# Kernel tuning notes

Measured on AMD Instinct MI355X. Metric: run time of the kernel, lower is better.

Reference implementation:

```python
"""Hybrid decoder trunk: 2 layers of parallel head groups (differential attention | causal multi-scale pooling) + SwiGLU FFN.

Inputs:
  x          (BATCH, SEQ, D_MODEL)            residual-stream input
  norm1_g    (DEPTH, D_MODEL)                 pre-mixer RMSNorm gains
  w_in       (DEPTH, D_MODEL, IN_WIDTH)       single combined input projection [q | k | v | pool]
  lam_qk     (DEPTH, 4, DIFF_HEAD_DIM)        lambda re-parameterisation vectors (q1, k1, q2, k2)
  subln_g    (DEPTH, DIFF_V_DIM)              per-head RMSNorm gain of differential attention
  pool_w     (DEPTH, N_POOL_GROUPS, C, C)     per-group linear map of the pooling mixer
  pool_scale (DEPTH, POOL_WIDTH)              per-channel scale of the pooling mixer
  w_out      (DEPTH, MIX_WIDTH, D_MODEL)      single output projection over concatenated head groups
  norm2_g    (DEPTH, D_MODEL)                 pre-FFN RMSNorm gains
  w_gate, w_up (DEPTH, D_MODEL, D_FF); w_down (DEPTH, D_FF, D_MODEL)  SwiGLU FFN
  final_g    (D_MODEL,)                       final RMSNorm gain
Output: (BATCH, SEQ, D_MODEL)
"""
import math
import jax, jax.numpy as jnp
from jax import lax

D_MODEL = 1024
BATCH = 8
SEQ = 2048
DEPTH = 2

MIX_WIDTH = D_MODEL
ATTN_WIDTH = MIX_WIDTH // 2
POOL_WIDTH = MIX_WIDTH - ATTN_WIDTH
N_DIFF_HEADS = 4
DIFF_HEAD_DIM = ATTN_WIDTH // N_DIFF_HEADS // 2
DIFF_V_DIM = 2 * DIFF_HEAD_DIM
POOL_WINDOWS = (2, 4, 8, 16)
N_POOL_GROUPS = len(POOL_WINDOWS)
POOL_GROUP_DIM = POOL_WIDTH // N_POOL_GROUPS
IN_WIDTH = 3 * ATTN_WIDTH + POOL_WIDTH
FF_MULTIPLE = 256
D_FF = ((8 * D_MODEL + 3 * FF_MULTIPLE - 1) // (3 * FF_MULTIPLE)) * FF_MULTIPLE
Q_BLOCK = 128
NORM_EPS = 1e-5


def rms_norm(x, g):
    xf = x.astype(jnp.float32)
    y = xf * lax.rsqrt(jnp.mean(xf * xf, axis=-1, keepdims=True) + NORM_EPS)
    return (y * g.astype(jnp.float32)).astype(x.dtype)


def lambda_init(layer):
    return 0.8 - 0.6 * math.exp(-0.3 * layer)


def diff_attention(q, k, v, lam):
    """q, k: (B, S, H, 2, d); v: (B, S, H, 2d); lam: scalar f32.
    Causal (softmax(q1 k1^T) - lam * softmax(q2 k2^T)) v, swept over 128-query blocks
    against the causal key prefix. Returns (B, S, H, 2d)."""
    seq = q.shape[1]
    scale = DIFF_HEAD_DIM ** -0.5
    q1 = jnp.transpose(q[:, :, :, 0, :], (0, 2, 1, 3)) * scale
    q2 = jnp.transpose(q[:, :, :, 1, :], (0, 2, 1, 3)) * scale
    k1 = jnp.transpose(k[:, :, :, 0, :], (0, 2, 1, 3))
    k2 = jnp.transpose(k[:, :, :, 1, :], (0, 2, 1, 3))
    vh = jnp.transpose(v, (0, 2, 1, 3)).astype(jnp.float32)
    outs = []
    for blk in range(seq // Q_BLOCK):
        start = blk * Q_BLOCK
        end = start + Q_BLOCK
        mask = jnp.arange(end)[None, :] <= (start + jnp.arange(Q_BLOCK))[:, None]
        s1 = jnp.einsum('bhqd,bhkd->bhqk', q1[:, :, start:end], k1[:, :, :end]).astype(jnp.float32)
        s2 = jnp.einsum('bhqd,bhkd->bhqk', q2[:, :, start:end], k2[:, :, :end]).astype(jnp.float32)
        s1 = jnp.where(mask, s1, -jnp.inf)
        s2 = jnp.where(mask, s2, -jnp.inf)
        attn = jax.nn.softmax(s1, axis=-1) - lam * jax.nn.softmax(s2, axis=-1)
        outs.append(jnp.einsum('bhqk,bhkv->bhqv', attn, vh[:, :, :end]))
    o = jnp.concatenate(outs, axis=2)
    return jnp.transpose(o, (0, 2, 1, 3)).astype(v.dtype)


def causal_multiscale_pool(u, pool_w, pool_scale):
    """u: (B, S, POOL_WIDTH). Group g: trailing mean over POOL_WINDOWS[g] positions
    (cumulative-sum form, count clipped at the sequence start) minus the token,
    then per-group linear map; finally per-channel scale."""
    seq = u.shape[1]
    pos_count = (jnp.arange(seq) + 1)[None, :, None]
    ys = []
    for g, w in enumerate(POOL_WINDOWS):
        ug = u[..., g * POOL_GROUP_DIM:(g + 1) * POOL_GROUP_DIM].astype(jnp.float32)
        cs = jnp.cumsum(ug, axis=1)
        prev = jnp.pad(cs, ((0, 0), (w, 0), (0, 0)))[:, :seq]
        count = jnp.minimum(pos_count, w).astype(jnp.float32)
        resid = (cs - prev) / count - ug
        ys.append(jnp.einsum('bsc,cd->bsd', resid, pool_w[g].astype(jnp.float32)))
    y = jnp.concatenate(ys, axis=-1) * pool_scale.astype(jnp.float32)
    return y.astype(u.dtype)


def setup_inputs(seed: int = 0) -> dict:
    key = jax.random.key(seed)
    ks = jax.random.split(key, 14)
    f32 = jnp.float32
    def nrm(k, shape, fan_in):
        return jax.random.normal(k, shape, f32) * (fan_in ** -0.5)
    def gain(k, shape):
        return 1.0 + 0.02 * jax.random.normal(k, shape, f32)
    return {
        "x": jax.random.normal(ks[0], (BATCH, SEQ, D_MODEL), f32),
        "norm1_g": gain(ks[1], (DEPTH, D_MODEL)),
        "w_in": nrm(ks[2], (DEPTH, D_MODEL, IN_WIDTH), D_MODEL),
        "lam_qk": 0.1 * jax.random.normal(ks[3], (DEPTH, 4, DIFF_HEAD_DIM), f32),
        "subln_g": gain(ks[4], (DEPTH, DIFF_V_DIM)),
        "pool_w": nrm(ks[5], (DEPTH, N_POOL_GROUPS, POOL_GROUP_DIM, POOL_GROUP_DIM), POOL_GROUP_DIM),
        "pool_scale": gain(ks[6], (DEPTH, POOL_WIDTH)),
        "w_out": nrm(ks[7], (DEPTH, MIX_WIDTH, D_MODEL), MIX_WIDTH),
        "norm2_g": gain(ks[8], (DEPTH, D_MODEL)),
        "w_gate": nrm(ks[9], (DEPTH, D_MODEL, D_FF), D_MODEL),
        "w_up": nrm(ks[10], (DEPTH, D_MODEL, D_FF), D_MODEL),
        "w_down": nrm(ks[11], (DEPTH, D_FF, D_MODEL), D_FF),
        "final_g": gain(ks[12], (D_MODEL,)),
    }


def reference(x, norm1_g, w_in, lam_qk, subln_g, pool_w, pool_scale, w_out,
              norm2_g, w_gate, w_up, w_down, final_g):
    bsz, seq, _ = x.shape
    for layer in range(DEPTH):
        lam0 = lambda_init(layer)
        h = rms_norm(x, norm1_g[layer])
        proj = jnp.einsum('bsd,de->bse', h, w_in[layer])
        q = proj[..., :ATTN_WIDTH].reshape(bsz, seq, N_DIFF_HEADS, 2, DIFF_HEAD_DIM)
        k = proj[..., ATTN_WIDTH:2 * ATTN_WIDTH].reshape(bsz, seq, N_DIFF_HEADS, 2, DIFF_HEAD_DIM)
        v = proj[..., 2 * ATTN_WIDTH:3 * ATTN_WIDTH].reshape(bsz, seq, N_DIFF_HEADS, DIFF_V_DIM)
        u = proj[..., 3 * ATTN_WIDTH:]
        lq = lam_qk[layer].astype(jnp.float32)
        lam = (jnp.exp(jnp.sum(lq[0] * lq[1])) - jnp.exp(jnp.sum(lq[2] * lq[3])) + lam0)
        a = diff_attention(q, k, v, lam)
        a = (rms_norm(a, subln_g[layer]) * (1.0 - lam0)).reshape(bsz, seq, ATTN_WIDTH)
        p = causal_multiscale_pool(u, pool_w[layer], pool_scale[layer])
        mixed = jnp.concatenate([a, p], axis=-1)
        x = x + jnp.einsum('bse,ed->bsd', mixed, w_out[layer])
        h2 = rms_norm(x, norm2_g[layer])
        gate = jnp.einsum('bsd,df->bsf', h2, w_gate[layer])
        up = jnp.einsum('bsd,df->bsf', h2, w_up[layer])
        x = x + jnp.einsum('bsf,fd->bsd', jax.nn.silu(gate) * up, w_down[layer])
    return rms_norm(x, final_g)
```

## Files before the change

### kernel.hip

```cpp
#include <hip/hip_runtime.h>
#include <cstdio>
#include <cstdint>
#include <cmath>

constexpr int BATCH = 8, SEQ = 2048, DM = 1024, DEPTH = 2, M = BATCH * SEQ;
constexpr int NH = 4, DV = 128, ATTW = 512, INW = 2048, DFF = 2816, NGU = 2 * DFF;
constexpr float EPS = 1e-5f;
constexpr float C2 = 0.125f * 1.4426950408889634f;
constexpr float LAM0_0 = 0.2f, LAM0_1 = 0.35550906759096926f;
constexpr int NSSQ = 16;

#define MK_ONE_LAUNCH 1
#define MK_NAIVE_MASK 0u
namespace pg8 {
#define PG8_LAS __attribute__((address_space(3)))
typedef unsigned short bf16_t;
typedef short bf16x8 __attribute__((ext_vector_type(8)));
typedef float f32x4 __attribute__((ext_vector_type(4)));
typedef unsigned u32x4 __attribute__((ext_vector_type(4)));
constexpr int BM = 256, BK = 64, HALF = 128, HTB = HALF * BK * 2  , STAGE_BYTES = 8 * HTB, NXCD = 8, WGM = 8;

__host__ __device__ __forceinline__ int lds_byte(int r, int c) { const int st = (r >> 4) * 2 + (c >> 5), rr = r & 15, cc = c & 31, ob = rr * 64 + cc * 2; return st * 1024 + (ob ^ (((ob >> 9) & 1) << 5)); }
__host__ __device__ __forceinline__ void stage_rc(int b, int& R, int& C) { const int st = b / 1024, sb = b % 1024, swz = sb ^ (((sb >> 9) & 1) << 5); R = (st >> 1) * 16 + swz / 64; C = (st & 1) * 32 + (swz % 64) / 2; }
__host__ __device__ __forceinline__ int perm32(int rho) { const int n = rho >> 4, i = rho & 15; return 8 * (i >> 2) + 4 * n + (i & 3); }
// ... 184 lines not shown
#pragma unroll
                    for (int n = 0; n < 2; ++n) acc[a][b][m][n] = (f32x4){0.f, 0.f, 0.f, 0.f};
        cur = nxt; cA = nA; cB = nB; ++ui;
        if constexpr (ALIGN_EPI) { if (wr == 1) PG8_BAR; }
    }
    PG8_WAIT_V(0);
    if constexpr (!ALIGN_EPI) { if (wr == 0) PG8_BAR; }
    PG8_BAR;
    if constexpr (Epi::AFTER_DRAIN) { E.fused(acc, cur, wr, wc, fr, fq, lds, wid, lane); S.done(cur); }
#undef PG8_SA
#undef PG8_SB
#undef PG8_STAGE
#undef PG8_LDA
#undef PG8_LDB
#undef PG8_MMA
#undef PG8_WAIT_V
#undef PG8_WAIT_L
#undef PG8_BAR
#undef PG8_SCHED
}
}
namespace dattn {
typedef unsigned short bf16_t;
typedef short bf16x8 __attribute__((ext_vector_type(8)));
typedef short s16x4 __attribute__((ext_vector_type(4)));
typedef float f32x16 __attribute__((ext_vector_type(16)));
typedef float f32x4 __attribute__((ext_vector_type(4)));
typedef unsigned u32x4 __attribute__((ext_vector_type(4)));
typedef short v4i16_t __attribute__((ext_vector_type(4)));
#define DA_LAS __attribute__((address_space(3)))
typedef DA_LAS const char* lds_cptr;
constexpr int QB = 128, KVBLK = 64, PITCH = INW, NSLOT = 3, SLOTB = 16384;
constexpr int LDS_K = 0, LDS_V = NSLOT * SLOTB, LDS_WS = 2 * NSLOT * SLOTB, LDS_BYTES = LDS_WS + 8 * 256;
constexpr int LDS_XCH = 0;
constexpr float THR = 6.0f;
__device__ __forceinline__ int crow(int r, int hi) { return (r & 3) + 8 * (r >> 2) + 4 * hi; }
__device__ __forceinline__ void glds16(const void* gsrc, unsigned lds_dst) { unsigned keep;
    asm volatile("s_mov_b32 %0, m0\n\ts_mov_b32 m0, %2\n\ts_nop 0\n\tglobal_load_lds_dwordx4 %1, off\n\ts_mov_b32 m0, %0" : "=&s"(keep) : "v"(gsrc), "s"(lds_dst) : "memory"); }
typedef float f32x2_t __attribute__((ext_vector_type(2))); typedef __bf16 bf16x2_t __attribute__((ext_vector_type(2)));
__device__ __forceinline__ unsigned cvtpk_s(float lo, float hi) { f32x2_t v = {lo, hi}; bf16x2_t b = __builtin_convertvector(v, bf16x2_t); return __builtin_bit_cast(unsigned, b); }
__device__ __forceinline__ s16x4 vtr(lds_cptr p) { return __builtin_bit_cast(s16x4, __builtin_amdgcn_ds_read_tr16_b64_v4i16((DA_LAS v4i16_t*)p)); }
#define DA_WAIT_BAR(N) asm volatile("s_waitcnt vmcnt(" #N ") lgkmcnt(0)\n\ts_barrier" ::: "memory")
#define DA_MFMA(a, b, c) __builtin_amdgcn_mfma_f32_32x32x16_bf16(a, b, c, 0, 0, 0)

__device__ __forceinline__ void attn_unit(int b, int h, int qb, const bf16_t* PROJ, bf16_t* MIX, float lam, const float* sg, float oml0, char* shm) {
    int tid_o = threadIdx.x; asm volatile("" : "+v"(tid_o));
    const int tid = tid_o, lane = tid & 63, r32 = lane & 31, hi = lane >> 5;
    const int wid = __builtin_amdgcn_readfirstlane(tid >> 6), c = wid >> 2, wq = wid & 3;
    const long rowbase = (long)b * SEQ; const int q0 = qb * QB;
    const bf16_t* Qw = PROJ + (rowbase + q0 + wq * 32) * PITCH + h * 128 + c * 64;
    const bf16_t* Kh = PROJ + rowbase * PITCH + ATTW + h * 128;
    const bf16_t* Vh = PROJ + rowbase * PITCH + 2 * ATTW + h * 128;
    const unsigned lds0 = (unsigned)(uintptr_t)shm;
    const lds_cptr shm3 = (lds_cptr)shm;
    DA_LAS float* wsf = (DA_LAS float*)(shm3 + LDS_WS) + wid * 64;
    const bf16_t* ksrc = Kh + (long)lane * PITCH + wid * 8;
    const bf16_t* vsrc = Vh + (long)(16 * (wid & 3) + (lane >> 2)) * PITCH + (wid >> 2) * 32 + (lane & 3) * 8;
    const unsigned kdst = lds0 + LDS_K + wid * 1024, vdst = lds0 + LDS_V + wid * 1024;
#define DA_RFL(x) ((unsigned)__builtin_amdgcn_readfirstlane((int)(x)))
#define DA_DMA_TILE(t, slot) do { const long go_ = (long)(t) * KVBLK * PITCH; const unsigned so_ = (unsigned)(slot); \
        glds16(ksrc + go_, DA_RFL(kdst + so_)); glds16(ksrc + go_ + 64, DA_RFL(kdst + so_ + 8192)); \
        glds16(vsrc + go_, DA_RFL(vdst + so_)); glds16(vsrc + go_ + 64, DA_RFL(vdst + so_ + 8192)); } while (0)
    const int NT = 2 * (qb + 1);
    DA_DMA_TILE(0, 0); DA_DMA_TILE(1, SLOTB);
    bf16x8 qr[4];
#pragma unroll
    for (int d0 = 0; d0 < 4; ++d0) qr[d0] = *(const bf16x8*)(Qw + (long)r32 * PITCH + d0 * 16 + hi * 8);
    float m = -1e30f, l = 0.f;
    f32x16 o[4];
#pragma unroll
    for (int i = 0; i < 4; ++i) o[i] = f32x16{};
    int s_cur = 0, s_nxt = SLOTB, s_free = 2 * SLOTB;
    const lds_cptr kp0 = shm3 + LDS_K + c * 8192 + hi * 1024 + r32 * 16;
    const lds_cptr vp0 = shm3 + LDS_V + ((lane >> 4) & 1) * 32 + (lane & 3) * 8 + (4 * hi + ((lane & 15) >> 2)) * 64;
    const int qrel = wq * 32 + r32;
    for (int t = 0; t < NT; ++t) {
        if (t + 1 < NT) { DA_WAIT_BAR(4); } else { DA_WAIT_BAR(0); }
        if (t + 2 < NT) DA_DMA_TILE(t + 2, s_free);
        f32x16 p0 = f32x16{}, p1 = f32x16{};
        { const lds_cptr kp = kp0 + s_cur;
#pragma unroll
          for (int d0 = 0; d0 < 4; ++d0) { const bf16x8 b0 = *(const DA_LAS bf16x8*)(kp + d0 * 2048), b1 = *(const DA_LAS bf16x8*)(kp + d0 * 2048 + 512);
              p0 = DA_MFMA(b0, qr[d0], p0); p1 = DA_MFMA(b1, qr[d0], p1); } }
        if (t >= NT - 2) { const int kb = 64 * (t - (NT - 2)) + 4 * hi;
#pragma unroll
            for (int r = 0; r < 16; ++r) { const int kv = kb + (r & 3) + 8 * (r >> 2); if (kv > qrel) p0[r] = -INFINITY; if (kv + 32 > qrel) p1[r] = -INFINITY; } }
        float rm = fmaxf(p0[0], p1[0]);
#pragma unroll
        for (int r = 1; r < 16; ++r) rm = fmaxf(rm, fmaxf(p0[r], p1[r]));
        { auto rr = __builtin_amdgcn_permlane32_swap(__float_as_uint(rm), __float_as_uint(rm), false, false); rm = fmaxf(__uint_as_float(rr[0]), __uint_as_float(rr[1])); }
        if (__any(rm > m + THR)) {
            const float mn = fmaxf(m, rm), f = __builtin_amdgcn_exp2f(m - mn); m = mn; l *= f;
            if (hi == 0) wsf[r32] = f;
#pragma unroll
            for (int r = 0; r < 16; ++r) { const float fr_ = wsf[crow(r, hi)];
#pragma unroll
                for (int db = 0; db < 4; ++db) o[db][r] *= fr_; }
        }
        float sacc = 0.f;
#pragma unroll
        for (int r = 0; r < 16; ++r) { p0[r] = __builtin_amdgcn_exp2f(p0[r] - m); p1[r] = __builtin_amdgcn_exp2f(p1[r] - m); sacc += p0[r] + p1[r]; }
        l += sacc;
        u32x4 pw[4];
#pragma unroll
        for (int i = 0; i < 4; ++i) { pw[0][i] = cvtpk_s(p0[2 * i], p0[2 * i + 1]); pw[1][i] = cvtpk_s(p0[8 + 2 * i], p0[9 + 2 * i]); pw[2][i] = cvtpk_s(p1[2 * i], p1[2 * i + 1]); pw[3][i] = cvtpk_s(p1[8 + 2 * i], p1[9 + 2 * i]); }
        { const lds_cptr vp = vp0 + s_cur;
#pragma unroll
          for (int db = 0; db < 4; ++db)
#pragma unroll
              for (int ks = 0; ks < 4; ++ks) { const s16x4 lo = vtr(vp + db * 4096 + ks * 1024), hv = vtr(vp + db * 4096 + ks * 1024 + 512);
                  const bf16x8 vf = (bf16x8){lo[0], lo[1], lo[2], lo[3], hv[0], hv[1], hv[2], hv[3]};
                  o[db] = DA_MFMA(__builtin_bit_cast(bf16x8, pw[ks]), vf, o[db]); } }
        { const int tmp = s_cur; s_cur = s_nxt; s_nxt = s_free; s_free = tmp; }
    }
    { auto rr = __builtin_amdgcn_permlane32_swap(__float_as_uint(l), __float_as_uint(l), false, false); l = __uint_as_float(rr[0]) + __uint_as_float(rr[1]); }
    if (hi == 0) wsf[32 + r32] = (c == 1 ? lam : 1.0f) / l;
    asm volatile("s_waitcnt lgkmcnt(0)\n\ts_barrier" ::: "memory");
    DA_LAS float* xch = (DA_LAS float*)(shm3 + LDS_XCH) + wq * 4096;
    if (c == 1) {
#pragma unroll
        for (int r = 0; r < 16; ++r) { const float rl = wsf[32 + crow(r, hi)];
#pragma unroll
            for (int db = 0; db < 4; ++db) xch[(db * 16 + r) * 64 + lane] = o[db][r] * rl; }
    }
    asm volatile("s_waitcnt lgkmcnt(0)\n\ts_barrier" ::: "memory");
    if (c == 0) {
#pragma unroll
        for (int r = 0; r < 16; ++r) { const float rl = wsf[32 + crow(r, hi)];
#pragma unroll
            for (int db = 0; db < 4; ++db) o[db][r] = o[db][r] * rl - xch[(db * 16 + r) * 64 + lane]; }
        asm volatile("s_waitcnt lgkmcnt(0)" ::: "memory");
#pragma unroll
        for (int r = 0; r < 16; ++r)
#pragma unroll
            for (int db = 0; db < 4; ++db) xch[crow(r, hi) * 128 + db * 32 + r32] = o[db][r];
        asm volatile("s_waitcnt lgkmcnt(0)" ::: "memory");
        const int dcol = 8 * (lane & 15);
        const f32x4 g0 = *(const f32x4*)(sg + dcol), g1 = *(const f32x4*)(sg + dcol + 4);
        bf16_t* Ow = MIX + (rowbase + q0 + wq * 32) * DM + h * 128 + dcol;
#pragma unroll
        for (int i = 0; i < 8; ++i) { const int row = 4 * i + (lane >> 4);
            const f32x4 v0 = *(const DA_LAS f32x4*)(xch + row * 128 + dcol), v1 = *(const DA_LAS f32x4*)(xch + row * 128 + dcol + 4);
            float ss = ((v0[0] * v0[0] + v0[1] * v0[1]) + (v0[2] * v0[2] + v0[3] * v0[3])) + ((v1[0] * v1[0] + v1[1] * v1[1]) + (v1[2] * v1[2] + v1[3] * v1[3]));
            ss += __shfl_xor(ss, 1); ss += __shfl_xor(ss, 2); ss += __shfl_xor(ss, 4); ss += __shfl_xor(ss, 8);
            const float rs = oml0 / sqrtf(ss * (1.0f / DV) + EPS);
            const f32x4 y0 = v0 * g0 * rs, y1 = v1 * g1 * rs;
            u32x4 w; w.x = cvtpk_s(y0[0], y0[1]); w.y = cvtpk_s(y0[2], y0[3]); w.z = cvtpk_s(y1[0], y1[1]); w.w = cvtpk_s(y1[2], y1[3]);
            *(u32x4*)(Ow + (long)row * DM) = w; }
    }
    asm volatile("s_waitcnt lgkmcnt(0)\n\ts_barrier" ::: "memory");
#undef DA_DMA_TILE
#undef DA_RFL
}
__device__ __forceinline__ void pool_item(const bf16_t* PROJ, bf16_t* MIX, int row, int cg) {
    const int c8 = cg * 8, w = 2 << (cg >> 4), t = row & (SEQ - 1), n = (t + 1 < w) ? (t + 1) : w;
    const bf16_t* up = PROJ + (size_t)row * INW + 3 * ATTW + c8;
    float s[8];
#pragma unroll
    for (int j = 0; j < 8; ++j) s[j] = 0.f;
    u32x4 cur = *(const u32x4*)up;
    for (int i = 0; i < n; ++i) { const u32x4 v = *(const u32x4*)(up - (size_t)i * INW);
#pragma unroll
        for (int j = 0; j < 4; ++j) { s[2 * j] += __uint_as_float(v[j] << 16); s[2 * j + 1] += __uint_as_float(v[j] & 0xffff0000u); } }
    const float rn = 1.0f / (float)n; u32x4 o;
#pragma unroll
    for (int j = 0; j < 4; ++j) o[j] = cvtpk_s(s[2 * j] * rn - __uint_as_float(cur[j] << 16), s[2 * j + 1] * rn - __uint_as_float(cur[j] & 0xffff0000u));
    *(u32x4*)(MIX + (size_t)row * DM + ATTW + c8) = o;
}
__device__ __forceinline__ void attn_pool_phase(char* lds, const bf16_t* PROJ, bf16_t* MIX, const float* lam_qk, float lam0, const float* sg, int vcu, int G) {
    const int lane = threadIdx.x & 63;
    float s1 = lam_qk[lane] * lam_qk[64 + lane], s2 = lam_qk[128 + lane] * lam_qk[192 + lane];
#pragma unroll
    for (int o = 1; o < 64; o <<= 1) { s1 += __shfl_xor(s1, o); s2 += __shfl_xor(s2, o); }
    const float lam = expf(s1) - expf(s2) + lam0;
    for (int v = vcu; v < BATCH * NH * 8; v += G) { const int bh = v >> 3, s = v & 7;
        attn_unit(bh >> 2, bh & 3, s, PROJ, MIX, lam, sg, 1.0f - lam0, lds);
        attn_unit(bh >> 2, bh & 3, 15 - s, PROJ, MIX, lam, sg, 1.0f - lam0, lds); }
    for (int it = vcu * 512 + (int)threadIdx.x; it < M * 64; it += G * 512) pool_item(PROJ, MIX, it >> 6, it & 63);
}
#undef DA_WAIT_BAR
#undef DA_MFMA
}

constexpr int NWAVES = 8;
constexpr int NPHASE = 2 + 5 * DEPTH;
constexpr size_t MiB = 1u << 20;
constexpr size_t WS_CTL = 0, CTL_ZERO_BYTES = 65536;
constexpr size_t WS_W1 = 1 * MiB;
constexpr size_t WS_WO = 9 * MiB;
constexpr size_t WS_WGU = 13 * MiB;
constexpr size_t WS_WD = 35 * MiB;
constexpr size_t WS_SSQ = 46 * MiB;
constexpr size_t WS_XB = 48 * MiB;
constexpr size_t WS_PROJ = 80 * MiB;
constexpr size_t WS_MIX = 144 * MiB;
constexpr size_t WS_H = 80 * MiB;
constexpr size_t WS_END = 176 * MiB;
static_assert(WS_H + (size_t)M * DFF * 2 <= WS_END && WS_MIX + (size_t)M * DM * 2 <= WS_END && WS_SSQ + (size_t)M * NSSQ * 4 <= WS_XB, "ws map");
constexpr int CW_BAR = 1024;
constexpr int RING_OFF = 0, RING_BYTES = 131072;
constexpr int LDSCTL_OFF = RING_BYTES, MISC_OFF = LDSCTL_OFF + 320;
constexpr int LDS_BYTES = 147456;
static_assert(MISC_OFF + 128 <= LDS_BYTES && dattn::LDS_BYTES <= RING_BYTES && pg8::STAGE_BYTES <= RING_BYTES, "LDS map");

#define GAS __attribute__((address_space(1)))
#define LAS __attribute__((address_space(3)))
typedef unsigned short bf16;
typedef unsigned v4u __attribute__((ext_vector_type(4)));
typedef unsigned v2u __attribute__((ext_vector_type(2)));
typedef float f32x4 __attribute__((ext_vector_type(4)));
typedef short bf16x8 __attribute__((ext_vector_type(8)));
typedef GAS unsigned gu32;
#define RLX_AGENT __ATOMIC_RELAXED, __HIP_MEMORY_SCOPE_AGENT
#define LDS_WAIT() asm volatile("s_waitcnt lgkmcnt(0)" ::: "memory")
__device__ __forceinline__ unsigned f2bf(float f) { unsigned u = __builtin_bit_cast(unsigned, f); return (u + 0x7fffu + ((u >> 16) & 1u)) >> 16; }
__device__ __forceinline__ unsigned pk2(float lo, float hi) { return f2bf(lo) | (f2bf(hi) << 16); }
__device__ __forceinline__ float bf2f(bf16 b) { return __builtin_bit_cast(float, (unsigned)b << 16); }

#define XB_TMO      128
#define XB_XCNT(j)  (256  + 64 * (j))
#define XB_XSUB(j)  (1280 + 64 * (j))
#define XB_XGEN(j)  (2304 + 64 * (j))
#define XB_TOP      3328
#define XB_TOPGEN   3392
#define XCD_BAR_WORDS 3456
#define XB_SPIN_CAP (1u << 18)

__device__ __forceinline__ unsigned xb_ld(unsigned* p)              { return __hip_atomic_load(p, __ATOMIC_RELAXED, __HIP_MEMORY_SCOPE_AGENT); }
__device__ __forceinline__ unsigned xb_add(unsigned* p, unsigned v) { return __hip_atomic_fetch_add(p, v, __ATOMIC_RELAXED, __HIP_MEMORY_SCOPE_AGENT); }
__device__ __forceinline__ unsigned xb_xcc_id() { return (unsigned)__builtin_amdgcn_s_getreg((3 << 11) | 20) & 0xFu; }
#define XB_SPIN(cond, bar) do { unsigned _sp = 0; while (cond) { __builtin_amdgcn_s_sleep(1); \
    if ((++_sp & 255u) == 0u) { if (xb_ld(&(bar)[XB_TMO])) break; if (_sp > XB_SPIN_CAP) { atomicAdd(&(bar)[XB_TMO], 1u); break; } } } } while (0)

struct XcdBarrier {
    unsigned* bar; unsigned x;
    volatile LAS unsigned* st;
};

__device__ __forceinline__ XcdBarrier xcd_barrier_post(unsigned* bar, volatile LAS unsigned* st) {
    XcdBarrier b; b.bar = bar; b.x = xb_xcc_id(); b.st = st;
    if (threadIdx.x == 0) (void)xb_add(&bar[XB_XCNT(b.x)], 1u);
    return b;
}
__device__ __forceinline__ void xcd_barrier_complete(unsigned* bar, unsigned x, unsigned& nloc, unsigned& nx) {
    const unsigned G = gridDim.x * gridDim.y * gridDim.z;
    unsigned sum, cnt, mine, sp = 0u;
    for (;;) {
        sum = 0u; cnt = 0u; mine = 0u;
#pragma unroll
        for (unsigned j = 0; j < 16; ++j) { const unsigned c = xb_ld(&bar[XB_XCNT(j)]); sum += c; cnt += (c > 0u) ? 1u : 0u; mine = (j == x) ? c : mine; }
        if (sum == G) break;
        __builtin_amdgcn_s_sleep(1);
        if ((++sp & 255u) == 0u) { if (xb_ld(&bar[XB_TMO])) break; if (sp > XB_SPIN_CAP) { atomicAdd(&bar[XB_TMO], 1u); break; } }
    }
    nloc = mine > 0u ? mine : 1u; nx = cnt > 0u ? cnt : 1u;
}

__device__ __forceinline__ void xcd_barrier(const XcdBarrier& b) {
    asm volatile("s_waitcnt vmcnt(0)" ::: "memory");
    __syncthreads();
    if (threadIdx.x == 0) {
        unsigned* bar = b.bar;
        __builtin_amdgcn_s_waitcnt(0);
        unsigned nloc = b.st[0], nx = b.st[1];
        if (nloc == 0u) { xcd_barrier_complete(bar, b.x, nloc, nx); b.st[0] = nloc; b.st[1] = nx; }
        const unsigned old = xb_add(&bar[XB_XSUB(b.x)], 1u);
        const unsigned gen = old / nloc;
        if (old + 1u == (gen + 1u) * nloc) {
            __builtin_amdgcn_fence(__ATOMIC_RELEASE, "agent");
            asm volatile("s_waitcnt vmcnt(0)" ::: "memory");
            const unsigned og = xb_add(&bar[XB_TOP], 1u);
            const unsigned tg = og / nx;
            if (og + 1u == (tg + 1u) * nx) xb_add(&bar[XB_TOPGEN], 1u);
            else XB_SPIN(xb_ld(&bar[XB_TOPGEN]) == tg, bar);
            __builtin_amdgcn_fence(__ATOMIC_ACQUIRE, "agent");
            xb_add(&bar[XB_XGEN(b.x)], 1u);
            asm volatile("s_waitcnt vmcnt(0)" ::: "memory");
        } else {
            XB_SPIN(xb_ld(&bar[XB_XGEN(b.x)]) == gen, bar);
            __builtin_amdgcn_fence(__ATOMIC_ACQUIRE, "agent");
            asm volatile("s_waitcnt vmcnt(0)" ::: "memory");
        }
    }
    __syncthreads();
}

__device__ __forceinline__ float wave_sum(float v) {
#pragma unroll
    for (int o = 1; o < 64; o <<= 1) v += __shfl_xor(v, o);
    return v;
}
__device__ __forceinline__ void transpose_item(const float* W, int N, bf16* WT, int ldk, int k0, int n0, int rbase, LAS float* scr, int lane) {
#pragma unroll 8
    for (int i = 0; i < 32; ++i) { const int kk = 2 * i + (lane >> 5); scr[kk * 33 + (lane & 31)] = W[(size_t)(k0 + kk) * N + n0 + (lane & 31)]; }
    LDS_WAIT(); asm volatile("" ::: "memory");
    const int c = lane & 7;
#pragma unroll
    for (int j = 0; j < 4; ++j) { const int n = (lane >> 3) + 8 * j; const LAS float* s = scr + (8 * c) * 33 + n;
        v4u o; o.x = pk2(s[0 * 33], s[1 * 33]); o.y = pk2(s[2 * 33], s[3 * 33]); o.z = pk2(s[4 * 33], s[5 * 33]); o.w = pk2(s[6 * 33], s[7 * 33]);
        *(GAS v4u*)(WT + (size_t)(rbase + n) * ldk + k0 + 8 * c) = o; }
    LDS_WAIT(); asm volatile("" ::: "memory");
}
struct Ptrs {
    const float *x, *norm1_g, *w_in, *lam_qk, *subln_g, *pool_w, *pool_scale, *w_out, *norm2_g, *w_gate, *w_up, *w_down, *final_g;
    float* out; bf16 *W1, *WO, *WGU, *WD, *XB, *PROJ, *MIX, *H; float* SSQ;
};
__device__ __forceinline__ void p0_prologue(const Ptrs& P, LAS unsigned char* lds, int vcu, int G, int wave, int lane) {
    LAS float* scr = (LAS float*)(lds + RING_OFF + wave * 16384);
    const int gw = vcu * NWAVES + wave, NGW = G * NWAVES;
    constexpr int I_IN = (DM / 64) * (INW / 32), I_OUT = (ATTW / 64) * (DM / 32), I_G = (DM / 64) * (DFF / 32), I_D = (DFF / 64) * (DM / 32), I_LAYER = I_IN + I_OUT + 2 * I_G + I_D;
    for (int it = gw; it < DEPTH * I_LAYER; it += NGW) {
        const int l = it / I_LAYER; int r = it % I_LAYER;
        if (r < I_IN) { const int nb = INW / 32; transpose_item(P.w_in + (size_t)l * DM * INW, INW, P.W1 + (size_t)l * INW * DM, DM, 64 * (r / nb), 32 * (r % nb), 32 * (r % nb), scr, lane); continue; } r -= I_IN;
        if (r < I_OUT) { const int nb = DM / 32; transpose_item(P.w_out + (size_t)l * DM * DM, DM, P.WO + (size_t)l * DM * DM, DM, 64 * (r / nb), 32 * (r % nb), 32 * (r % nb), scr, lane); continue; } r -= I_OUT;
        if (r < 2 * I_G) { const int up = r >= I_G; if (up) r -= I_G; const int nb = DFF / 32, n0 = 32 * (r % nb);
            transpose_item((up ? P.w_up : P.w_gate) + (size_t)l * DM * DFF, DFF, P.WGU + (size_t)l * NGU * DM, DM, 64 * (r / nb), n0, 256 * (n0 / 128) + (n0 % 128) + 128 * up, scr, lane); continue; } r -= 2 * I_G;
        { const int nb = DM / 32; transpose_item(P.w_down + (size_t)l * DFF * DM, DM, P.WD + (size_t)l * DM * DFF, DFF, 64 * (r / nb), 32 * (r % nb), 32 * (r % nb), scr, lane); }
    }
    for (int idx = vcu * 512 + (int)threadIdx.x; idx < DEPTH * 512 * 1024; idx += G * 512) {
        const int l = idx >> 19, n = idx & 1023, gc = (idx >> 10) & 511, g = gc >> 7, c = gc & 127;
        const float* pw = P.pool_w + (size_t)l * 4 * 128 * 128 + ((size_t)g * 128 + c) * 128; const float* sc = P.pool_scale + l * 512 + 128 * g;
        const float* wo = P.w_out + (size_t)l * DM * DM + (size_t)(512 + 128 * g) * DM + n;
        float acc = 0.f;
#pragma unroll 8
        for (int d = 0; d < 128; ++d) acc = fmaf(pw[d] * sc[d], wo[(size_t)d * DM], acc);
        P.WO[(size_t)l * DM * DM + (size_t)n * DM + 512 + gc] = (bf16)f2bf(acc);
    }
    for (int row = gw; row < M; row += NGW) {
        const GAS f32x4* xr = (const GAS f32x4*)(P.x + (size_t)row * DM) + lane; const GAS f32x4* gr = (const GAS f32x4*)P.norm1_g + lane; float s = 0.f;
#pragma unroll
        for (int j = 0; j < 4; ++j) { const f32x4 v = xr[64 * j], gg = gr[64 * j]; s += (v.x * v.x + v.y * v.y) + (v.z * v.z + v.w * v.w);
            v2u o; o.x = pk2(v.x * gg.x, v.y * gg.y); o.y = pk2(v.z * gg.z, v.w * gg.w); *((GAS v2u*)(P.XB + (size_t)row * DM) + lane + 64 * j) = o; }
        s = wave_sum(s);
        if (lane < 4) *((GAS f32x4*)(P.SSQ + (size_t)row * NSSQ) + lane) = (f32x4){lane == 0 ? s : 0.f, 0.f, 0.f, 0.f};
    }
}
__device__ __forceinline__ void final_norm(float* outp, const float* fg, int vcu, int G, int wave, int lane) {
    const int gw = vcu * NWAVES + wave, NGW = G * NWAVES;
    for (int row = gw; row < M; row += NGW) {
        GAS f32x4* xr = (GAS f32x4*)(outp + (size_t)row * DM) + lane; const GAS f32x4* gr = (const GAS f32x4*)fg + lane;
        f32x4 v[4]; float s = 0.f;
#pragma unroll
        for (int j = 0; j < 4; ++j) { v[j] = xr[64 * j]; s += (v[j].x * v[j].x + v[j].y * v[j].y) + (v[j].z * v[j].z + v[j].w * v[j].w); }
        const float r = 1.0f / sqrtf(wave_sum(s) * (1.0f / DM) + EPS);
#pragma unroll
        for (int j = 0; j < 4; ++j) xr[64 * j] = v[j] * r * gr[64 * j];
    }
}

struct Args { const float* in[13]; float* out; unsigned char* ws; int ph_lo, ph_hi; };
typedef const __attribute__((address_space(4))) Args* kargs_t;
#define KARGS(A_) kargs_t A_ = (kargs_t)__builtin_amdgcn_kernarg_segment_ptr(); asm volatile("" : "+s"(A_))
__device__ __forceinline__ void fill_ptrs(Ptrs& P, kargs_t A) {
    unsigned char* ws = A->ws;
    P.x = A->in[0]; P.norm1_g = A->in[1]; P.w_in = A->in[2]; P.lam_qk = A->in[3]; P.subln_g = A->in[4]; P.pool_w = A->in[5]; P.pool_scale = A->in[6]; P.w_out = A->in[7];
    P.norm2_g = A->in[8]; P.w_gate = A->in[9]; P.w_up = A->in[10]; P.w_down = A->in[11]; P.final_g = A->in[12]; P.out = A->out;
    P.W1 = (bf16*)(ws + WS_W1); P.WO = (bf16*)(ws + WS_WO); P.WGU = (bf16*)(ws + WS_WGU); P.WD = (bf16*)(ws + WS_WD); P.XB = (bf16*)(ws + WS_XB);
    P.PROJ = (bf16*)(ws + WS_PROJ); P.MIX = (bf16*)(ws + WS_MIX); P.H = (bf16*)(ws + WS_H); P.SSQ = (float*)(ws + WS_SSQ);
}
__global__ void __launch_bounds__(NWAVES * 64, 2) mk_fwd(Args args) {
    extern __shared__ __attribute__((aligned(16))) unsigned char lds_raw[];
    LAS unsigned char* lds = (LAS unsigned char*)lds_raw;
    volatile LAS unsigned* MISC = (volatile LAS unsigned*)(lds + MISC_OFF);
    const int tid = threadIdx.x, lane = tid & 63, wave = __builtin_amdgcn_readfirstlane(tid >> 6);
    const int G = gridDim.x; const int bx = blockIdx.x; const int vcu = (G % 8 == 0) ? (bx % 8) * (G / 8) + bx / 8 : bx;
    for (int u = tid; u < (LDS_BYTES - LDSCTL_OFF) / 4; u += NWAVES * 64) ((LAS unsigned*)(lds + LDSCTL_OFF))[u] = 0u;
    __syncthreads();
    const int lo = args.ph_lo, hi = args.ph_hi;
    XcdBarrier bar; bar.bar = (unsigned*)(args.ws + WS_CTL) + CW_BAR; bar.x = 0; bar.st = nullptr;
    if (hi - lo > 1) bar = xcd_barrier_post((unsigned*)(args.ws + WS_CTL) + CW_BAR, MISC + 8);
#ifndef MK_EN
#define MK_EN 0xffu
#endif
#define IN(k) (lo <= (k) && (k) < hi)
#define SEAM(k) do { if (IN(k) && IN((k) + 1)) xcd_barrier(bar); } while (0)

    if (IN(0) && (MK_EN & 1u)) { KARGS(A); Ptrs P; fill_ptrs(P, A); p0_prologue(P, lds, vcu, G, wave, lane); SEAM(0); }

    for (int l = 0; l < DEPTH; ++l) {
        const int pb = 1 + 5 * l;
        if (IN(pb) && (MK_EN & 2u)) {
            KARGS(A); unsigned char* ws = A->ws;
            pg8::Gemm g{(const bf16*)(ws + WS_XB), (const bf16*)(ws + WS_W1) + (size_t)l * INW * DM, M, INW, DM}; pg8::StaticOrder S; S.init(M, INW, G, bx);
            pg8::EpiProj E{(bf16*)(ws + WS_PROJ), (const float*)(ws + WS_SSQ)};
            pg8::gemm_phase<pg8::EpiProj, pg8::StaticOrder, true, true>(lds + RING_OFF, g, S, E);
            SEAM(pb);
        }
        if (IN(pb + 1) && (MK_EN & 4u)) {
            KARGS(A); unsigned char* ws = A->ws;
            dattn::attn_pool_phase((char*)lds_raw + RING_OFF, (const bf16*)(ws + WS_PROJ), (bf16*)(ws + WS_MIX), A->in[3] + l * 256, l == 0 ? LAM0_0 : LAM0_1, A->in[4] + l * DV, vcu, G);
            SEAM(pb + 1);
        }
        if (IN(pb + 2) && (MK_EN & 8u)) {
            KARGS(A); unsigned char* ws = A->ws; float* out = A->out;
            pg8::Gemm g{(const bf16*)(ws + WS_MIX), (const bf16*)(ws + WS_WO) + (size_t)l * DM * DM, M, DM, DM}; pg8::StaticOrder S; S.init(M, DM, G, bx);
            pg8::EpiRes E{l == 0 ? A->in[0] : out, out, (bf16*)(ws + WS_XB), A->in[8] + l * DM, (float*)(ws + WS_SSQ)};
            pg8::gemm_phase<pg8::EpiRes, pg8::StaticOrder, true, true>(lds + RING_OFF, g, S, E);
            SEAM(pb + 2);
        }
        if (IN(pb + 3) && (MK_EN & 16u)) {
            KARGS(A); unsigned char* ws = A->ws;
            pg8::Gemm g{(const bf16*)(ws + WS_XB), (const bf16*)(ws + WS_WGU) + (size_t)l * NGU * DM, M, NGU, DM}; pg8::StaticOrder S; S.init(M, NGU, G, bx);
            pg8::EpiSwiglu E{(bf16*)(ws + WS_H), (const float*)(ws + WS_SSQ)};
            pg8::gemm_phase<pg8::EpiSwiglu, pg8::StaticOrder, true, true>(lds + RING_OFF, g, S, E);
            SEAM(pb + 3);
        }
        if (IN(pb + 4) && (MK_EN & 32u)) {
            KARGS(A); unsigned char* ws = A->ws; float* out = A->out;
            pg8::Gemm g{(const bf16*)(ws + WS_H), (const bf16*)(ws + WS_WD) + (size_t)l * DM * DFF, M, DM, DFF}; pg8::StaticOrder S; S.init(M, DM, G, bx);
            pg8::EpiRes E{out, out, (l + 1 < DEPTH) ? (bf16*)(ws + WS_XB) : nullptr, A->in[1] + (l + 1 < DEPTH ? (l + 1) * DM : 0), (float*)(ws + WS_SSQ)};
            pg8::gemm_phase<pg8::EpiRes, pg8::StaticOrder, true, true>(lds + RING_OFF, g, S, E);
            SEAM(pb + 4);
        }
    }
    if (IN(NPHASE - 1) && (MK_EN & 64u)) { KARGS(A); final_norm(A->out, A->in[12], vcu, G, wave, lane); }
#undef IN
#undef SEAM
}

#ifndef MK_ONE_LAUNCH
#define MK_ONE_LAUNCH 1
#endif
#ifndef MK_NAIVE_MASK
#define MK_NAIVE_MASK 0u
#endif
#if !MK_ONE_LAUNCH
constexpr size_t WS_LAM = 47 * MiB;
__global__ void __launch_bounds__(256) k_transpose(const float* __restrict__ W, int K, int N, bf16* __restrict__ WT, int ldk, int row_off, int mode) {
    __shared__ float scr_all[4][64 * 33];
    const int wave = threadIdx.x >> 6, lane = threadIdx.x & 63;
    float* scr = scr_all[wave];
    const int nblk = N / 32, nitems = (K / 64) * nblk;
    for (int item = blockIdx.x * 4 + wave; item < nitems; item += gridDim.x * 4) {
        const int kb = item / nblk, nb = item % nblk, k0 = 64 * kb, n0 = 32 * nb;
        for (int i = 0; i < 32; ++i) { const int kk = 2 * i + (lane >> 5); scr[kk * 33 + (lane & 31)] = W[(size_t)(k0 + kk) * N + n0 + (lane & 31)]; }
        __builtin_amdgcn_wave_barrier(); asm volatile("s_waitcnt lgkmcnt(0)" ::: "memory");
        const int c = lane & 7;
        const int rbase = (mode == 1) ? (256 * (n0 / 128) + (n0 % 128) + row_off) : (row_off + n0);
        for (int j = 0; j < 4; ++j) { const int n = (lane >> 3) + 8 * j; const float* s = scr + (8 * c) * 33 + n;
            uint4 o; o.x = pk2(s[0 * 33], s[1 * 33]); o.y = pk2(s[2 * 33], s[3 * 33]); o.z = pk2(s[4 * 33], s[5 * 33]); o.w = pk2(s[6 * 33], s[7 * 33]);
            *(uint4*)(WT + (size_t)(rbase + n) * ldk + k0 + 8 * c) = o; }
        asm volatile("s_waitcnt lgkmcnt(0)" ::: "memory"); __builtin_amdgcn_wave_barrier();
    }
}
__global__ void __launch_bounds__(256) k_fold_pool(const float* __restrict__ pool_w, const float* __restrict__ scale, const float* __restrict__ w_out, bf16* __restrict__ WoT) {
    const int idx = blockIdx.x * 256 + threadIdx.x;
    const int n = idx & 1023, gc = idx >> 10, g = gc >> 7, c = gc & 127;
    const float* pw = pool_w + ((size_t)g * 128 + c) * 128; const float* sc = scale + 128 * g; const float* wo = w_out + (size_t)(512 + 128 * g) * DM + n;
    float acc = 0.f;
    for (int d = 0; d < 128; ++d) acc = fmaf(pw[d] * sc[d], wo[(size_t)d * DM], acc);
    WoT[(size_t)n * DM + 512 + gc] = (bf16)f2bf(acc);
}
__global__ void k_lambda(const float* __restrict__ lam_qk, float* __restrict__ lam_out) {
    const int l = threadIdx.x; if (l >= DEPTH) return;
    const float* q = lam_qk + l * 256; float s1 = 0.f, s2 = 0.f;
    for (int i = 0; i < 64; ++i) { s1 += q[i] * q[64 + i]; s2 += q[128 + i] * q[192 + i]; }
    lam_out[l] = expf(s1) - expf(s2) + (l == 0 ? LAM0_0 : LAM0_1);
}
__global__ void __launch_bounds__(256) k_prep_x(const float* __restrict__ x, const float* __restrict__ g, bf16* __restrict__ XB, float* __restrict__ SSQ) {
    const int row = blockIdx.x * 4 + (threadIdx.x >> 6), lane = threadIdx.x & 63;
    const f32x4* xr = (const f32x4*)(x + (size_t)row * DM) + lane; const f32x4* gr = (const f32x4*)g + lane;
    float s = 0.f;
    for (int j = 0; j < 4; ++j) { const f32x4 v = xr[64 * j], gg = gr[64 * j]; s += (v.x * v.x + v.y * v.y) + (v.z * v.z + v.w * v.w);
        uint2 o; o.x = pk2(v.x * gg.x, v.y * gg.y); o.y = pk2(v.z * gg.z, v.w * gg.w); *((uint2*)(XB + (size_t)row * DM) + lane + 64 * j) = o; }
    for (int o = 1; o < 64; o <<= 1) s += __shfl_xor(s, o);
    if (lane < 4) *((f32x4*)(SSQ + (size_t)row * NSSQ) + lane) = (f32x4){lane == 0 ? s : 0.f, 0.f, 0.f, 0.f};
}
enum { EPI_PROJ = 0, EPI_RES = 1, EPI_SWIGLU = 2 };
struct EpiArgs { bf16* outb; float* outf; const float* base; const float* SSQ; int ldc; int pad; };
template <int EPI, int NB> __global__ void __launch_bounds__(256) k_gemm(const bf16* __restrict__ A, const bf16* __restrict__ Bt, int K, EpiArgs e) {
    const int lane = threadIdx.x & 63, w = threadIdx.x >> 6, fr = lane & 15, fq = lane >> 4;
    const int m0 = blockIdx.y * 128 + 64 * (w >> 1), n0 = blockIdx.x * (NB * 128) + 64 * (w & 1);
    f32x4 acc[NB][4][4];
    for (int g = 0; g < NB; ++g) for (int i = 0; i < 4; ++i) for (int j = 0; j < 4; ++j) acc[g][i][j] = (f32x4){0.f, 0.f, 0.f, 0.f};
    const bf16* ap = A + (size_t)(m0 + fr) * K + 8 * fq; const bf16* bp = Bt + (size_t)(n0 + fr) * K + 8 * fq;
    for (int k0 = 0; k0 < K; k0 += 32) {
        bf16x8 af[4], bfr[NB][4];
#pragma unroll
        for (int i = 0; i < 4; ++i) af[i] = *(const bf16x8*)(ap + (size_t)(16 * i) * K + k0);
#pragma unroll
        for (int g = 0; g < NB; ++g)
#pragma unroll
            for (int j = 0; j < 4; ++j) bfr[g][j] = *(const bf16x8*)(bp + (size_t)(128 * g + 16 * j) * K + k0);
#pragma unroll
        for (int g = 0; g < NB; ++g)
#pragma unroll
            for (int i = 0; i < 4; ++i)
#pragma unroll
                for (int j = 0; j < 4; ++j) acc[g][i][j] = __builtin_amdgcn_mfma_f32_16x16x32_bf16(bfr[g][j], af[i], acc[g][i][j], 0, 0, 0);
    }
#pragma unroll
    for (int i = 0; i < 4; ++i) {
        const int row = m0 + 16 * i + fr;
        if (EPI == EPI_PROJ) {
            const float r = pg8::rstd16(e.SSQ, row);
#pragma unroll
            for (int j = 0; j < 4; ++j) { const int col = n0 + 16 * j + 4 * fq; const float s = (col < ATTW) ? r * C2 : r; const f32x4 v = acc[0][i][j] * s;
                uint2 o; o.x = pk2(v.x, v.y); o.y = pk2(v.z, v.w); *(uint2*)(e.outb + (size_t)row * e.ldc + col) = o; }
        } else if (EPI == EPI_RES) {
#pragma unroll
            for (int j = 0; j < 4; ++j) { const int col = n0 + 16 * j + 4 * fq; const f32x4 b = *(const f32x4*)(e.base + (size_t)row * e.ldc + col);
                *(f32x4*)(e.outf + (size_t)row * e.ldc + col) = b + acc[0][i][j]; }
        } else {
            const float r = pg8::rstd16(e.SSQ, row);
#pragma unroll
            for (int j = 0; j < 4; ++j) { const int col = blockIdx.x * 128 + 64 * (w & 1) + 16 * j + 4 * fq;
                const f32x4 gt = acc[0][i][j] * r, up = acc[NB - 1][i][j] * r; f32x4 h;
                for (int q = 0; q < 4; ++q) h[q] = gt[q] / (1.0f + __expf(-gt[q])) * up[q];
                uint2 o; o.x = pk2(h.x, h.y); o.y = pk2(h.z, h.w); *(uint2*)(e.outb + (size_t)row * e.ldc + col) = o; }
        }
    }
}
__global__ void __launch_bounds__(128) k_attn_naive(const bf16* __restrict__ PROJ, bf16* __restrict__ MIX, const float* __restrict__ lamp, int layer, const float* __restrict__ subln_g, float one_minus_lam0) {
    __shared__ float s1[SEQ], s2[SEQ], qv[128], red[8];
    const int tid = threadIdx.x, qpos = blockIdx.x, h = blockIdx.y, b = blockIdx.z;
    const size_t row = (size_t)b * SEQ + qpos;
    qv[tid] = bf2f(PROJ[row * INW + h * 128 + tid]);
    __syncthreads();
    float m1 = -INFINITY, m2 = -INFINITY;
    for (int j = tid; j <= qpos; j += 128) {
        const bf16* kr = PROJ + ((size_t)b * SEQ + j) * INW + ATTW + h * 128; float a1 = 0.f, a2 = 0.f;
        for (int d = 0; d < 64; ++d) { a1 += qv[d] * bf2f(kr[d]); a2 += qv[64 + d] * bf2f(kr[64 + d]); }
        s1[j] = a1; s2[j] = a2; m1 = fmaxf(m1, a1); m2 = fmaxf(m2, a2);
    }
    for (int o = 1; o < 64; o <<= 1) { m1 = fmaxf(m1, __shfl_xor(m1, o)); m2 = fmaxf(m2, __shfl_xor(m2, o)); }
    if ((tid & 63) == 0) { red[tid >> 6] = m1; red[2 + (tid >> 6)] = m2; }
    __syncthreads();
    m1 = fmaxf(red[0], red[1]); m2 = fmaxf(red[2], red[3]);
    float l1 = 0.f, l2 = 0.f;
    for (int j = tid; j <= qpos; j += 128) { const float p1 = exp2f(s1[j] - m1), p2 = exp2f(s2[j] - m2); s1[j] = p1; s2[j] = p2; l1 += p1; l2 += p2; }
    for (int o = 1; o < 64; o <<= 1) { l1 += __shfl_xor(l1, o); l2 += __shfl_xor(l2, o); }
    if ((tid & 63) == 0) { red[4 + (tid >> 6)] = l1; red[6 + (tid >> 6)] = l2; }
    __syncthreads();
    l1 = red[4] + red[5]; l2 = red[6] + red[7];
    float o1 = 0.f, o2 = 0.f;
    const bf16* vp = PROJ + (size_t)b * SEQ * INW + 2 * ATTW + h * 128 + tid;
    for (int j = 0; j <= qpos; ++j) { const float v = bf2f(vp[(size_t)j * INW]); o1 = fmaf(s1[j], v, o1); o2 = fmaf(s2[j], v, o2); }
    const float lam = lamp[layer];
    const float a = o1 / l1 - lam * (o2 / l2);
    float ss = a * a;
    for (int o = 1; o < 64; o <<= 1) ss += __shfl_xor(ss, o);
    __syncthreads();
    if ((tid & 63) == 0) red[tid >> 6] = ss;
    __syncthreads();
    ss = red[0] + red[1];
    const float y = a * (1.0f / sqrtf(ss * (1.0f / DV) + EPS)) * subln_g[tid] * one_minus_lam0;
    MIX[row * DM + h * 128 + tid] = (bf16)f2bf(y);
}
__global__ void __launch_bounds__(256) k_pool_naive(const bf16* __restrict__ PROJ, bf16* __restrict__ MIX) {
    const int idx = blockIdx.x * 256 + threadIdx.x, c = idx & 511, row = idx >> 9, t = row & (SEQ - 1), g = c >> 7, w = 2 << g;
    const int n = (t + 1 < w) ? (t + 1) : w;
    const bf16* up = PROJ + (size_t)row * INW + 3 * ATTW + c; float s = 0.f;
    for (int i = 0; i < n; ++i) s += bf2f(*(up - (size_t)i * INW));
    MIX[(size_t)row * DM + ATTW + c] = (bf16)f2bf(s / (float)n - bf2f(*up));
}
__global__ void __launch_bounds__(256) k_final(float* __restrict__ x, const float* __restrict__ g) {
    const int row = blockIdx.x * 4 + (threadIdx.x >> 6), lane = threadIdx.x & 63;
    f32x4* xr = (f32x4*)(x + (size_t)row * DM) + lane; const f32x4* gr = (const f32x4*)g + lane;
    f32x4 v[4]; float s = 0.f;
    for (int j = 0; j < 4; ++j) { v[j] = xr[64 * j]; s += (v[j].x * v[j].x + v[j].y * v[j].y) + (v[j].z * v[j].z + v[j].w * v[j].w); }
    for (int o = 1; o < 64; o <<= 1) s += __shfl_xor(s, o);
    const float r = 1.0f / sqrtf(s * (1.0f / DM) + EPS);
    for (int j = 0; j < 4; ++j) xr[64 * j] = v[j] * r * gr[64 * j];
}
static void naive_phase(int p, const Ptrs& P, unsigned char* ws, hipStream_t stream) {
    float* LAM = (float*)(ws + WS_LAM);
    if (p == 0) {
        for (int l = 0; l < DEPTH; ++l) {
            k_transpose<<<512, 256, 0, stream>>>(P.w_in + (size_t)l * DM * INW, DM, INW, P.W1 + (size_t)l * INW * DM, DM, 0, 0);
            k_transpose<<<512, 256, 0, stream>>>(P.w_out + (size_t)l * DM * DM, ATTW, DM, P.WO + (size_t)l * DM * DM, DM, 0, 0);
            k_transpose<<<512, 256, 0, stream>>>(P.w_gate + (size_t)l * DM * DFF, DM, DFF, P.WGU + (size_t)l * NGU * DM, DM, 0, 1);
            k_transpose<<<512, 256, 0, stream>>>(P.w_up + (size_t)l * DM * DFF, DM, DFF, P.WGU + (size_t)l * NGU * DM, DM, 128, 1);
            k_transpose<<<512, 256, 0, stream>>>(P.w_down + (size_t)l * DFF * DM, DFF, DM, P.WD + (size_t)l * DM * DFF, DFF, 0, 0);
            k_fold_pool<<<512 * 1024 / 256, 256, 0, stream>>>(P.pool_w + (size_t)l * 4 * 128 * 128, P.pool_scale + l * 512, P.w_out + (size_t)l * DM * DM, P.WO + (size_t)l * DM * DM);
        }
        k_prep_x<<<M / 4, 256, 0, stream>>>(P.x, P.norm1_g, P.XB, P.SSQ);
        return;
    }
    if (p == NPHASE - 1) { k_final<<<M / 4, 256, 0, stream>>>(P.out, P.final_g); return; }
    const int l = (p - 1) / 5, k = (p - 1) % 5;
    if (k == 0) { EpiArgs e{P.PROJ, nullptr, nullptr, P.SSQ, INW, 0}; k_gemm<EPI_PROJ, 1><<<dim3(INW / 128, M / 128), 256, 0, stream>>>(P.XB, P.W1 + (size_t)l * INW * DM, DM, e); }
    if (k == 1) { k_lambda<<<1, 64, 0, stream>>>(P.lam_qk, LAM);
        k_attn_naive<<<dim3(SEQ, NH, BATCH), 128, 0, stream>>>(P.PROJ, P.MIX, LAM, l, P.subln_g + l * DV, 1.0f - (l == 0 ? LAM0_0 : LAM0_1));
        k_pool_naive<<<M * 512 / 256, 256, 0, stream>>>(P.PROJ, P.MIX); }
    if (k == 2) { EpiArgs e{nullptr, P.out, l == 0 ? P.x : P.out, nullptr, DM, 0}; k_gemm<EPI_RES, 1><<<dim3(DM / 128, M / 128), 256, 0, stream>>>(P.MIX, P.WO + (size_t)l * DM * DM, DM, e);
        k_prep_x<<<M / 4, 256, 0, stream>>>(P.out, P.norm2_g + l * DM, P.XB, P.SSQ); }
    if (k == 3) { EpiArgs e{P.H, nullptr, nullptr, P.SSQ, DFF, 0}; k_gemm<EPI_SWIGLU, 2><<<dim3(DFF / 128, M / 128), 256, 0, stream>>>(P.XB, P.WGU + (size_t)l * NGU * DM, DM, e); }
    if (k == 4) { EpiArgs e{nullptr, P.out, P.out, nullptr, DM, 0}; k_gemm<EPI_RES, 1><<<dim3(DM / 128, M / 128), 256, 0, stream>>>(P.H, P.WD + (size_t)l * DM * DFF, DFF, e);
        if (l + 1 < DEPTH) k_prep_x<<<M / 4, 256, 0, stream>>>(P.out, P.norm1_g + (l + 1) * DM, P.XB, P.SSQ); }
}
#endif

extern "C" void kernel_launch(void* const* d_in, const int* in_sizes, int n_in, void* d_out, int out_size, void* d_ws, size_t ws_size, hipStream_t stream) {
    static int grid = 0;
    if (grid == 0) {
        if (n_in != 13 || in_sizes[0] != M * DM || out_size != M * DM || ws_size < WS_END) { fprintf(stderr, "kernel_launch: unexpected shapes (n_in %d, ws %zu); nothing launched\n", n_in, ws_size); grid = -1; return; }
        int dev = 0, cus = 0, per_cu = 0;
        if (hipGetDevice(&dev) != hipSuccess || hipDeviceGetAttribute(&cus, hipDeviceAttributeMultiprocessorCount, dev) != hipSuccess) { fprintf(stderr, "kernel_launch: device query failed\n"); grid = -1; return; }
        if (hipFuncSetAttribute((const void*)mk_fwd, hipFuncAttributeMaxDynamicSharedMemorySize, LDS_BYTES) != hipSuccess) { fprintf(stderr, "kernel_launch: hipFuncSetAttribute failed\n"); grid = -1; return; }
        if (hipOccupancyMaxActiveBlocksPerMultiprocessor(&per_cu, (const void*)mk_fwd, NWAVES * 64, LDS_BYTES) != hipSuccess || per_cu < 1)
            fprintf(stderr, "kernel_launch: note: occupancy query reports %d workgroups per CU\n", per_cu);
        (void)hipGetLastError();
        grid = cus;
    }
    if (grid < 0) return;
    if (hipMemsetAsync((char*)d_ws + WS_CTL, 0, CTL_ZERO_BYTES, stream) != hipSuccess) { fprintf(stderr, "kernel_launch: hipMemsetAsync failed\n"); return; }
    Args a{};
    for (int i = 0; i < 13; ++i) a.in[i] = (const float*)d_in[i];
    a.out = (float*)d_out; a.ws = (unsigned char*)d_ws;
#if MK_ONE_LAUNCH
    a.ph_lo = 0; a.ph_hi = NPHASE;
    hipLaunchKernelGGL(mk_fwd, dim3(grid), dim3(NWAVES * 64), LDS_BYTES, stream, a);
#else
    unsigned char* ws = (unsigned char*)d_ws;
    Ptrs P;
    P.x = a.in[0]; P.norm1_g = a.in[1]; P.w_in = a.in[2]; P.lam_qk = a.in[3]; P.subln_g = a.in[4]; P.pool_w = a.in[5]; P.pool_scale = a.in[6]; P.w_out = a.in[7];
    P.norm2_g = a.in[8]; P.w_gate = a.in[9]; P.w_up = a.in[10]; P.w_down = a.in[11]; P.final_g = a.in[12]; P.out = a.out;
    P.W1 = (bf16*)(ws + WS_W1); P.WO = (bf16*)(ws + WS_WO); P.WGU = (bf16*)(ws + WS_WGU); P.WD = (bf16*)(ws + WS_WD); P.XB = (bf16*)(ws + WS_XB);
    P.PROJ = (bf16*)(ws + WS_PROJ); P.MIX = (bf16*)(ws + WS_MIX); P.H = (bf16*)(ws + WS_H); P.SSQ = (float*)(ws + WS_SSQ);
    for (int p = 0; p < NPHASE; ++p) {
        if ((MK_NAIVE_MASK >> p) & 1u) { naive_phase(p, P, ws, stream); continue; }
        a.ph_lo = p; a.ph_hi = p + 1;
        hipLaunchKernelGGL(mk_fwd, dim3(grid), dim3(NWAVES * 64), LDS_BYTES, stream, a);
    }
#endif
    const hipError_t le = hipPeekAtLastError();
    if (le != hipSuccess) fprintf(stderr, "kernel_launch: launch failed: %s (grid %d)\n", hipGetErrorName(le), grid);
}
```

Measured before the change: 1.239 ms.

## Restructure pooling, weight transpose and pool-fold prologue loops for wider, coalesced loads

The pooling mixer is rewritten so that each wave handles four rows of one group, with the window size fixed at compile time. Loads are unrolled and clamped, and masked FMAs replace the data-dependent loop, which removes divergence and serialized loads. The weight transpose now reads float4 vectors instead of scalar loads. The fold of pool_w into w_out now makes each thread compute 8 output channels, reusing each w_out load, and writes a 16-byte packed store instead of scattered bf16 stores. A debug-only duplicate-launch hook is also added behind an undefined macro.

After: 1.138 ms. 8.1% less time.

```diff
diff --git a/kernel.hip b/kernel.hip
--- a/kernel.hip
+++ b/kernel.hip
@@ -360,19 +360,22 @@
 #undef DA_DMA_TILE
 #undef DA_RFL
 }
-__device__ __forceinline__ void pool_item(const bf16_t* PROJ, bf16_t* MIX, int row, int cg) {
-    const int c8 = cg * 8, w = 2 << (cg >> 4), t = row & (SEQ - 1), n = (t + 1 < w) ? (t + 1) : w;
+template <int W> __device__ __forceinline__ void pool_rows4(const bf16_t* PROJ, bf16_t* MIX, int row0, int g, int lane) {
+    const int row = row0 + (lane >> 4), c8 = g * 128 + (lane & 15) * 8, t = row & (SEQ - 1);
     const bf16_t* up = PROJ + (size_t)row * INW + 3 * ATTW + c8;
+    u32x4 v[W];
+#pragma unroll
+    for (int i = 0; i < W; ++i) v[i] = *(const u32x4*)(up - (size_t)(i <= t ? i : t) * INW);
     float s[8];
 #pragma unroll
     for (int j = 0; j < 8; ++j) s[j] = 0.f;
-    u32x4 cur = *(const u32x4*)up;
-    for (int i = 0; i < n; ++i) { const u32x4 v = *(const u32x4*)(up - (size_t)i * INW);
-#pragma unroll
-        for (int j = 0; j < 4; ++j) { s[2 * j] += __uint_as_float(v[j] << 16); s[2 * j + 1] += __uint_as_float(v[j] & 0xffff0000u); } }
-    const float rn = 1.0f / (float)n; u32x4 o;
-#pragma unroll
-    for (int j = 0; j < 4; ++j) o[j] = cvtpk_s(s[2 * j] * rn - __uint_as_float(cur[j] << 16), s[2 * j + 1] * rn - __uint_as_float(cur[j] & 0xffff0000u));
+#pragma unroll
+    for (int i = 0; i < W; ++i) { const float msk = (i <= t) ? 1.0f : 0.0f;
+#pragma unroll
+        for (int j = 0; j < 4; ++j) { s[2 * j] = fmaf(msk, __uint_as_float(v[i][j] << 16), s[2 * j]); s[2 * j + 1] = fmaf(msk, __uint_as_float(v[i][j] & 0xffff0000u), s[2 * j + 1]); } }
+    const float rn = 1.0f / (float)((t + 1 < W) ? (t + 1) : W); u32x4 o;
+#pragma unroll
+    for (int j = 0; j < 4; ++j) o[j] = cvtpk_s(s[2 * j] * rn - __uint_as_float(v[0][j] << 16), s[2 * j + 1] * rn - __uint_as_float(v[0][j] & 0xffff0000u));
     *(u32x4*)(MIX + (size_t)row * DM + ATTW + c8) = o;
 }
 __device__ __forceinline__ void attn_pool_phase(char* lds, const bf16_t* PROJ, bf16_t* MIX, const float* lam_qk, float lam0, const float* sg, int vcu, int G) {
@@ -384,7 +387,10 @@
     for (int v = vcu; v < BATCH * NH * 8; v += G) { const int bh = v >> 3, s = v & 7;
         attn_unit(bh >> 2, bh & 3, s, PROJ, MIX, lam, sg, 1.0f - lam0, lds);
         attn_unit(bh >> 2, bh & 3, 15 - s, PROJ, MIX, lam, sg, 1.0f - lam0, lds); }
-    for (int it = vcu * 512 + (int)threadIdx.x; it < M * 64; it += G * 512) pool_item(PROJ, MIX, it >> 6, it & 63);
+    { const int wave = __builtin_amdgcn_readfirstlane((int)threadIdx.x >> 6);
+      for (int it = vcu * 8 + wave; it < M; it += G * 8) { const int g = it & 3, row0 = (it >> 2) * 4;
+          if (g == 0) pool_rows4<2>(PROJ, MIX, row0, 0, lane); else if (g == 1) pool_rows4<4>(PROJ, MIX, row0, 1, lane);
+          else if (g == 2) pool_rows4<8>(PROJ, MIX, row0, 2, lane); else pool_rows4<16>(PROJ, MIX, row0, 3, lane); } }
 }
 #undef DA_WAIT_BAR
 #undef DA_MFMA
@@ -499,8 +505,11 @@
     return v;
 }
 __device__ __forceinline__ void transpose_item(const float* W, int N, bf16* WT, int ldk, int k0, int n0, int rbase, LAS float* scr, int lane) {
-#pragma unroll 8
-    for (int i = 0; i < 32; ++i) { const int kk = 2 * i + (lane >> 5); scr[kk * 33 + (lane & 31)] = W[(size_t)(k0 + kk) * N + n0 + (lane & 31)]; }
+    f32x4 t[8];
+#pragma unroll
+    for (int i = 0; i < 8; ++i) t[i] = *(const GAS f32x4*)(W + (size_t)(k0 + 8 * i + (lane >> 3)) * N + n0 + 4 * (lane & 7));
+#pragma unroll
+    for (int i = 0; i < 8; ++i) { LAS float* d = scr + (8 * i + (lane >> 3)) * 33 + 4 * (lane & 7); d[0] = t[i][0]; d[1] = t[i][1]; d[2] = t[i][2]; d[3] = t[i][3]; }
     LDS_WAIT(); asm volatile("" ::: "memory");
     const int c = lane & 7;
 #pragma unroll
@@ -525,14 +534,20 @@
             transpose_item((up ? P.w_up : P.w_gate) + (size_t)l * DM * DFF, DFF, P.WGU + (size_t)l * NGU * DM, DM, 64 * (r / nb), n0, 256 * (n0 / 128) + (n0 % 128) + 128 * up, scr, lane); continue; } r -= 2 * I_G;
         { const int nb = DM / 32; transpose_item(P.w_down + (size_t)l * DFF * DM, DM, P.WD + (size_t)l * DM * DFF, DFF, 64 * (r / nb), 32 * (r % nb), 32 * (r % nb), scr, lane); }
     }
-    for (int idx = vcu * 512 + (int)threadIdx.x; idx < DEPTH * 512 * 1024; idx += G * 512) {
-        const int l = idx >> 19, n = idx & 1023, gc = (idx >> 10) & 511, g = gc >> 7, c = gc & 127;
-        const float* pw = P.pool_w + (size_t)l * 4 * 128 * 128 + ((size_t)g * 128 + c) * 128; const float* sc = P.pool_scale + l * 512 + 128 * g;
-        const float* wo = P.w_out + (size_t)l * DM * DM + (size_t)(512 + 128 * g) * DM + n;
-        float acc = 0.f;
-#pragma unroll 8
-        for (int d = 0; d < 128; ++d) acc = fmaf(pw[d] * sc[d], wo[(size_t)d * DM], acc);
-        P.WO[(size_t)l * DM * DM + (size_t)n * DM + 512 + gc] = (bf16)f2bf(acc);
+    for (int it = gw; it < DEPTH * 4 * 16 * 16; it += NGW) {
+        const int l = it >> 10, g = (it >> 8) & 3, c0 = ((it >> 4) & 15) * 8, n = (it & 15) * 64 + lane;
+        typedef const __attribute__((address_space(4))) float* cfp;
+        cfp pw = (cfp)(P.pool_w + (size_t)l * 4 * 128 * 128 + ((size_t)g * 128 + c0) * 128); cfp sc = (cfp)(P.pool_scale + l * 512 + 128 * g);
+        const GAS float* wo = (const GAS float*)(P.w_out + (size_t)l * DM * DM + (size_t)(512 + 128 * g) * DM + n);
+        float acc[8];
+#pragma unroll
+        for (int j = 0; j < 8; ++j) acc[j] = 0.f;
+#pragma unroll 16
+        for (int d = 0; d < 128; ++d) { const float w = wo[(size_t)d * DM] * sc[d];
+#pragma unroll
+            for (int j = 0; j < 8; ++j) acc[j] = fmaf(pw[j * 128 + d], w, acc[j]); }
+        v4u o; o.x = pk2(acc[0], acc[1]); o.y = pk2(acc[2], acc[3]); o.z = pk2(acc[4], acc[5]); o.w = pk2(acc[6], acc[7]);
+        *(GAS v4u*)(P.WO + (size_t)l * DM * DM + (size_t)n * DM + 512 + 128 * g + c0) = o;
     }
     for (int row = gw; row < M; row += NGW) {
         const GAS f32x4* xr = (const GAS f32x4*)(P.x + (size_t)row * DM) + lane; const GAS f32x4* gr = (const GAS f32x4*)P.norm1_g + lane; float s = 0.f;
@@ -830,6 +845,9 @@
         if ((MK_NAIVE_MASK >> p) & 1u) { naive_phase(p, P, ws, stream); continue; }
         a.ph_lo = p; a.ph_hi = p + 1;
         hipLaunchKernelGGL(mk_fwd, dim3(grid), dim3(NWAVES * 64), LDS_BYTES, stream, a);
+#ifdef MK_DUP_MASK
+        if ((MK_DUP_MASK >> p) & 1u) hipLaunchKernelGGL(mk_fwd, dim3(grid), dim3(NWAVES * 64), LDS_BYTES, stream, a);
+#endif
     }
 #endif
     const hipError_t le = hipPeekAtLastError();
```
